# Kernel tuning notes

Measured on AMD Instinct MI355X. Metric: run time of the kernel, lower is better.

Reference implementation:

```python
"""Hybrid chunk-causal streaming-encoder block (Hymba-style parallel head groups).

One trunk layer (DEPTH = 1), over all SEQ positions at once:
  mod  = SiLU(c) @ W_ada + b_ada -> adaLN (shift, scale, gate) for the mixer and the FFN sub-layer
  h    = RMSNorm(x) * (1 + scale) + shift
  P    = h @ W_in  (single combined input projection; columns partitioned as
         [conv B | conv C | conv h | MLA q-latent | MLA kv-latent | MLA rotary key])
  conv group : B * causal_depthwise_conv3(C * h_conv)           (D_MODEL/2 channels, 8 groups)
  MLA group  : multi-head latent attention, low-rank q and kv, decoupled rotary key,
               block-causal chunk mask (CHUNK = 64), swept in 128-query blocks
  x    = x + gate * W_out(concat(groupRMS(conv), groupRMS(MLA)))
  h2   = RMSNorm(x) * (1 + scale2) + shift2
  x    = x + gate2 * PEER(h2)   (product-key retrieval over 128^2 single-neuron experts)
  y    = RMSNorm(x)

Inputs: x (BATCH, SEQ, D_MODEL) f32, c (BATCH, D_MODEL) f32, per-layer weights with leading DEPTH axis.
Output: (BATCH, SEQ, D_MODEL).
"""
import jax, jax.numpy as jnp
from jax import lax
import numpy as np

D_MODEL = 2048
BATCH = 4
SEQ = 2048
DEPTH = 1

CHUNK = 64
Q_BLOCK = 128
D_CONV = D_MODEL // 2
CONV_GROUPS = 8
CONV_K = 3
QK_NOPE = 128
QK_ROPE = 64
V_HEAD = 128
MLA_HEADS = (D_MODEL // 2) // V_HEAD
D_ATTN_OUT = MLA_HEADS * V_HEAD
Q_LORA = D_MODEL // 4
KV_LORA = D_MODEL // 4
ROPE_THETA = 10000.0
D_MIX = D_CONV + D_ATTN_OUT
IN_SPLIT_SIZES = (D_CONV, D_CONV, D_CONV, Q_LORA, KV_LORA, QK_ROPE)
IN_COLS = sum(IN_SPLIT_SIZES)
PEER_HEADS = 8
PEER_N_KEYS = 128
PEER_N_EXPERTS = PEER_N_KEYS * PEER_N_KEYS
PEER_QDIM = 256
PEER_TOPK = 16
PEER_TOKEN_BLOCK = 128
N_MOD = 6
EPS = 1e-6
NEG_INF = -1e30


def rms_norm(x, g):
    x32 = x.astype(jnp.float32)
    y = x32 * lax.rsqrt(jnp.mean(x32 * x32, axis=-1, keepdims=True) + EPS)
    return (y * g.astype(jnp.float32)).astype(x.dtype)


def group_rms_norm(x, g, n_groups):
    shp = x.shape
    xg = x.reshape(shp[:-1] + (n_groups, shp[-1] // n_groups)).astype(jnp.float32)
    y = xg * lax.rsqrt(jnp.mean(xg * xg, axis=-1, keepdims=True) + EPS)
    return (y.reshape(shp) * g.astype(jnp.float32)).astype(x.dtype)


def rope_tables(seq, dim):
    inv = 1.0 / (ROPE_THETA ** (jnp.arange(0, dim, 2, dtype=jnp.float32) / dim))
    ang = jnp.arange(seq, dtype=jnp.float32)[:, None] * inv[None, :]
    return jnp.cos(ang), jnp.sin(ang)


def apply_rope(x, cos, sin):
    x32 = x.astype(jnp.float32)
    x1, x2 = jnp.split(x32, 2, axis=-1)
    out = jnp.concatenate([x1 * cos - x2 * sin, x2 * cos + x1 * sin], axis=-1)
    return out.astype(x.dtype)


def short_conv_mixer(b_gate, c_gate, h, conv_w):
    z = c_gate * h
    seq = z.shape[1]
    zp = jnp.pad(z, ((0, 0), (CONV_K - 1, 0), (0, 0)))
    y = conv_w[0] * zp[:, 0:seq]
    for k in range(1, CONV_K):
        y = y + conv_w[k] * zp[:, k:k + seq]
    return b_gate * y


def mla_attention(q_lat, kv_lat, k_rope_raw, g_q_lat, w_uq, g_kv_lat, w_ukv):
    bsz, seq, _ = q_lat.shape
    q = (rms_norm(q_lat, g_q_lat) @ w_uq).reshape(bsz, seq, MLA_HEADS, QK_NOPE + QK_ROPE)
    q_nope, q_rope = q[..., :QK_NOPE], q[..., QK_NOPE:]
    kv = (rms_norm(kv_lat, g_kv_lat) @ w_ukv).reshape(bsz, seq, MLA_HEADS, QK_NOPE + V_HEAD)
    k_nope, v = kv[..., :QK_NOPE], kv[..., QK_NOPE:]
    cos, sin = rope_tables(seq, QK_ROPE)
    q_rope = apply_rope(q_rope, cos[None, :, None, :], sin[None, :, None, :])
    k_rope = apply_rope(k_rope_raw, cos[None], sin[None])
    scale = (QK_NOPE + QK_ROPE) ** -0.5
    chunk_id = jnp.arange(seq) // CHUNK
    outs = []
    for blk in range(seq // Q_BLOCK):
        q0, q1 = blk * Q_BLOCK, (blk + 1) * Q_BLOCK
        s = (jnp.einsum('bqhd,bkhd->bhqk', q_nope[:, q0:q1], k_nope[:, :q1])
             + jnp.einsum('bqhr,bkr->bhqk', q_rope[:, q0:q1], k_rope[:, :q1])).astype(jnp.float32) * scale
        mask = chunk_id[None, :q1] <= chunk_id[q0:q1, None]
        s = jnp.where(mask, s, NEG_INF)
        p = jax.nn.softmax(s, axis=-1).astype(v.dtype)
        outs.append(jnp.einsum('bhqk,bkhd->bqhd', p, v[:, :q1]))
    o = jnp.concatenate(outs, axis=1)
    return o.reshape(bsz, seq, D_ATTN_OUT)


def peer_ffn(h, w_q, sub_keys, u_tab, v_tab):
    bsz, seq, d = h.shape
    q = (h @ w_q).reshape(bsz, seq, PEER_HEADS, 2, PEER_QDIM // 2)
    scores = jnp.einsum('bshpd,hpnd->bshpn', q, sub_keys).astype(jnp.float32)
    top_v, top_i = lax.top_k(scores, PEER_TOPK)
    cand = top_v[..., 0, :, None] + top_v[..., 1, None, :]
    cand = cand.reshape(bsz, seq, PEER_HEADS, PEER_TOPK * PEER_TOPK)
    best_v, best_i = lax.top_k(cand, PEER_TOPK)
    i1 = jnp.take_along_axis(top_i[..., 0, :], best_i // PEER_TOPK, axis=-1)
    i2 = jnp.take_along_axis(top_i[..., 1, :], best_i % PEER_TOPK, axis=-1)
    expert = i1 * PEER_N_KEYS + i2
    gate = jax.nn.softmax(best_v, axis=-1).astype(h.dtype)
    n_sel = PEER_HEADS * PEER_TOPK
    n_blk = (bsz * seq) // PEER_TOKEN_BLOCK
    hb = h.reshape(n_blk, PEER_TOKEN_BLOCK, d)
    eb = expert.reshape(n_blk, PEER_TOKEN_BLOCK, n_sel)
    gb = gate.reshape(n_blk, PEER_TOKEN_BLOCK, n_sel)

    def token_block(args):
        hx, ids, g = args
        u = u_tab[ids]
        a = jnp.einsum('td,tnd->tn', hx, u)
        act = jax.nn.gelu(a, approximate=False) * g
        return jnp.einsum('tn,tnd->td', act, v_tab[ids])

    out = lax.map(token_block, (hb, eb, gb))
    return out.reshape(bsz, seq, d)


def setup_inputs(seed: int = 0) -> dict:
    key = jax.random.key(seed)
    ks = jax.random.split(key, 20)
    f32 = jnp.float32
    nrm = lambda k, shape, s: jax.random.normal(k, shape, f32) * s
    gain = lambda k, shape: 1.0 + 0.02 * jax.random.normal(k, shape, f32)
    L = DEPTH
    return {
        'x': jax.random.normal(ks[0], (BATCH, SEQ, D_MODEL), f32),
        'c': jax.random.normal(ks[1], (BATCH, D_MODEL), f32),
        'w_ada': nrm(ks[2], (L, D_MODEL, N_MOD * D_MODEL), 0.5 * D_MODEL ** -0.5),
        'b_ada': nrm(ks[3], (L, N_MOD * D_MODEL), 0.02),
        'g_norm_mix': gain(ks[4], (L, D_MODEL)),
        'w_in': nrm(ks[5], (L, D_MODEL, IN_COLS), D_MODEL ** -0.5),
        'conv_w': nrm(ks[6], (L, CONV_K, D_CONV), CONV_K ** -0.5),
        'g_q_lat': gain(ks[7], (L, Q_LORA)),
        'w_uq': nrm(ks[8], (L, Q_LORA, MLA_HEADS * (QK_NOPE + QK_ROPE)), Q_LORA ** -0.5),
        'g_kv_lat': gain(ks[9], (L, KV_LORA)),
        'w_ukv': nrm(ks[10], (L, KV_LORA, MLA_HEADS * (QK_NOPE + V_HEAD)), KV_LORA ** -0.5),
        'g_out_conv': gain(ks[11], (L, D_CONV)),
        'g_out_attn': gain(ks[12], (L, D_ATTN_OUT)),
        'w_out': nrm(ks[13], (L, D_MIX, D_MODEL), D_MIX ** -0.5),
        'g_norm_ffn': gain(ks[14], (L, D_MODEL)),
        'peer_w_q': nrm(ks[15], (L, D_MODEL, PEER_HEADS * PEER_QDIM), D_MODEL ** -0.5),
        'peer_sub_keys': nrm(ks[16], (L, PEER_HEADS, 2, PEER_N_KEYS, PEER_QDIM // 2), (PEER_QDIM // 2) ** -0.5),
        'peer_u': nrm(ks[17], (L, PEER_N_EXPERTS, D_MODEL), D_MODEL ** -0.5),
        'peer_v': nrm(ks[18], (L, PEER_N_EXPERTS, D_MODEL), PEER_HEADS ** -0.5),
        'g_final': gain(ks[19], (D_MODEL,)),
    }


def reference(x, c, w_ada, b_ada, g_norm_mix, w_in, conv_w, g_q_lat, w_uq, g_kv_lat, w_ukv,
              g_out_conv, g_out_attn, w_out, g_norm_ffn, peer_w_q, peer_sub_keys, peer_u, peer_v, g_final):
    split_at = np.cumsum(IN_SPLIT_SIZES)[:-1].tolist()
    c_act = jax.nn.silu(c)
    for l in range(DEPTH):
        mod = c_act @ w_ada[l] + b_ada[l]
        sh_m, sc_m, gt_m, sh_f, sc_f, gt_f = [m[:, None, :] for m in jnp.split(mod, N_MOD, axis=-1)]
        h = rms_norm(x, g_norm_mix[l]) * (1 + sc_m) + sh_m
        proj = h @ w_in[l]
        b_g, c_g, h_c, q_lat, kv_lat, k_rope_raw = jnp.split(proj, split_at, axis=-1)
        conv_out = short_conv_mixer(b_g, c_g, h_c, conv_w[l])
        attn_out = mla_attention(q_lat, kv_lat, k_rope_raw, g_q_lat[l], w_uq[l],
                                 g_kv_lat[l], w_ukv[l])
        merged = jnp.concatenate([group_rms_norm(conv_out, g_out_conv[l], CONV_GROUPS),
                                  group_rms_norm(attn_out, g_out_attn[l], MLA_HEADS)], axis=-1)
        x = x + gt_m * (merged @ w_out[l])
        h2 = rms_norm(x, g_norm_ffn[l]) * (1 + sc_f) + sh_f
        x = x + gt_f * peer_ffn(h2, peer_w_q[l], peer_sub_keys[l], peer_u[l], peer_v[l])
    return rms_norm(x, g_final)
```

## Files before the change

### kernel.hip

```cpp
#include <hip/hip_runtime.h>
#include <cstdio>
#include <cstdint>

#ifndef N_LAUNCH_PER_PHASE
#define N_LAUNCH_PER_PHASE 0
#endif

#define DI __device__ __forceinline__
typedef unsigned short u16;
typedef __attribute__((ext_vector_type(8))) short bf16x8;
typedef __attribute__((ext_vector_type(16))) float f32x16;
typedef __attribute__((ext_vector_type(2))) __bf16 bf2_t;
typedef __attribute__((ext_vector_type(2))) float f2_t;
typedef __attribute__((ext_vector_type(4))) unsigned u32x4;
typedef __attribute__((ext_vector_type(2))) unsigned u32x2;
#define MFMA(a, b, c) __builtin_amdgcn_mfma_f32_32x32x16_bf16((a), (b), (c), 0, 0, 0)

constexpr int T_ = 8192, D_ = 2048, S_ = 2048;
constexpr int INC = 4160;
constexpr float EPS = 1e-6f;
constexpr int NPH = 13;

constexpr size_t al256(size_t x) { return (x + 255) & ~(size_t)255; }
constexpr size_t WS_BAR = 0;
// ... 275 lines not shown
    }
  amax = wave_max(amax);
  const float sc = amax > 0.f ? 127.f / amax : 0.f;
  if (lane == 0) scales[row] = amax * (1.f / 127.f);
#pragma unroll
  for (int j = 0; j < 2; ++j) {
    unsigned d[4];
#pragma unroll
    for (int q = 0; q < 4; ++q) { const float4 t = v[j * 4 + q]; d[q] = pack_i8x4(t.x * sc, t.y * sc, t.z * sc, t.w * sc); }
    *(uint4*)(dst + (size_t)row * 2048 + 1024 * j + lane * 16) = make_uint4(d[0], d[1], d[2], d[3]);
  }
}

DI void mod_item(const Params& p, int item, char* smem) {
  float* cact = (float*)(smem + 16);
  float* red = cact + 4 * 512;
  const int t = threadIdx.x;
  const int cgi = item % 192, ksp = item / 192, kbase = ksp * 512;
  const float* c = p.in[1]; const float* W = p.in[2];
  float* mod = (float*)(p.ws + WS_MODP);
  __syncthreads();
  for (int i = t; i < 4 * 512; i += 256) { float v = c[(i >> 9) * 2048 + kbase + (i & 511)]; cact[i] = v / (1.f + __expf(-v)); }
  __syncthreads();
  const int cq = t & 15, kl = t >> 4, c0 = cgi * 64;
  float acc[4][4];
#pragma unroll
  for (int b = 0; b < 4; ++b)
#pragma unroll
    for (int j = 0; j < 4; ++j) acc[b][j] = 0.f;
  const float* wp = W + (size_t)(kbase + kl) * 12288 + c0 + cq * 4;
#pragma unroll 8
  for (int i = 0; i < 32; ++i) {
    const int k = kl + 16 * i;
    float4 w4 = *(const float4*)(wp + (size_t)i * 16 * 12288);
#pragma unroll
    for (int b = 0; b < 4; ++b) {
      const float a = cact[b * 512 + k];
      acc[b][0] += a * w4.x; acc[b][1] += a * w4.y; acc[b][2] += a * w4.z; acc[b][3] += a * w4.w;
    }
  }
#pragma unroll
  for (int b = 0; b < 4; ++b)
#pragma unroll
    for (int j = 0; j < 4; ++j) red[(kl * 16 + cq) * 17 + b * 4 + j] = acc[b][j];
  __syncthreads();
  {
    const int b = t >> 6, col = t & 63, q = col >> 2, j = col & 3;
    float s = 0.f;
#pragma unroll
    for (int k2 = 0; k2 < 16; ++k2) s += red[(k2 * 16 + q) * 17 + b * 4 + j];
    mod[(size_t)ksp * 49152 + b * 12288 + c0 + col] = s;
  }
}

constexpr int P0_MOD = 768;
constexpr int P0_TIN = 32 * 65, P0_TUQ = 8 * 24, P0_TUKV = 8 * 32, P0_TOUT = 32 * 32, P0_TWQ = 32 * 32;
constexpr int P0_SK = 32, P0_UV = 0, P0_ROPE = 32;
DI void phase0(const Params& p, char* smem) {
  constexpr int o1 = P0_MOD, o2 = o1 + P0_TIN, o3 = o2 + P0_TUQ, o4 = o3 + P0_TUKV, o5 = o4 + P0_TOUT, o6 = o5 + P0_TWQ, o7 = o6 + P0_SK, o8 = o7 + P0_UV, o9 = o8 + P0_UV, o10 = o9 + P0_ROPE;
  for (int it = blockIdx.x; it < o10; it += gridDim.x) {
    if (it < o1) mod_item(p, it, smem);
    else if (it < o2) { int j = it - o1; transpose_item(p.in[5], INC, 2048, nullptr, (u16*)(p.ws + WS_WINT), j / 65, j % 65, smem); }
    else if (it < o3) { int j = it - o2; transpose_item(p.in[8], 1536, 512, p.in[7], (u16*)(p.ws + WS_WUQT), j / 24, j % 24, smem); }
    else if (it < o4) { int j = it - o3; transpose_item(p.in[10], 2048, 512, p.in[9], (u16*)(p.ws + WS_WUKVT), j / 32, j % 32, smem); }
    else if (it < o5) { int j = it - o4; int tk = j / 32; transpose_item(p.in[13], 2048, 2048, tk < 16 ? p.in[11] : p.in[12] - 1024, (u16*)(p.ws + WS_WOUTT), tk, j % 32, smem); }
    else if (it < o6) { int j = it - o5; transpose_item(p.in[15], 2048, 2048, nullptr, (u16*)(p.ws + WS_WQT), j / 32, j % 32, smem); }
    else if (it < o7) convert_item(p.in[16], (u16*)(p.ws + WS_SK), (size_t)(it - o6) * 8192);
    else if (it < o8) fp8_rows_item(p.in[17], (unsigned char*)(p.ws + WS_U), (float*)(p.ws + WS_USC), it - o7);
    else if (it < o9) fp8_rows_item(p.in[18], (unsigned char*)(p.ws + WS_V), (float*)(p.ws + WS_VSC), it - o8);
    else {
      float2* rope = (float2*)(p.ws + WS_ROPE);
      const int base = (it - o9) * 2048;
      for (int e = threadIdx.x; e < 2048; e += 256) {
        const int idx = base + e, pos = idx >> 5, j = idx & 31;
        const float inv = 1.0f / powf(10000.0f, (float)(2 * j) / 64.0f);
        const float ang = (float)pos * inv;
        rope[idx] = make_float2(cosf(ang), sinf(ang));
      }
    }
  }
}

template <bool Q8>
DI void norm_rows(const float* __restrict__ X, const float* __restrict__ g, const float* mod, int bstride, u16* __restrict__ out, unsigned char* __restrict__ outq, float* __restrict__ qscale) {
  const int lane = threadIdx.x & 63, w = threadIdx.x >> 6;
  for (int row = blockIdx.x * 4 + w; row < T_; row += gridDim.x * 4) {
    const float* xr = X + (size_t)row * D_;
    float4 v[8];
    float ss = 0.f;
#pragma unroll
    for (int j = 0; j < 8; ++j) { v[j] = *(const float4*)(xr + j * 256 + lane * 4); ss += v[j].x * v[j].x + v[j].y * v[j].y + v[j].z * v[j].z + v[j].w * v[j].w; }
    ss = wave_sum(ss);
    const float rstd = rsqrtf(ss * (1.f / D_) + EPS);
    const int b = row >> 11;
    const float* sh = mod + b * bstride;
    const float* sc = sh + 2048;
    float amax = 0.f;
#pragma unroll
    for (int j = 0; j < 8; ++j) {
      const int d = j * 256 + lane * 4;
      const float4 gg = *(const float4*)(g + d), s4 = *(const float4*)(sc + d), h4 = *(const float4*)(sh + d);
      const float o0 = v[j].x * rstd * gg.x * (1.f + s4.x) + h4.x;
      const float o1 = v[j].y * rstd * gg.y * (1.f + s4.y) + h4.y;
      const float o2 = v[j].z * rstd * gg.z * (1.f + s4.z) + h4.z;
      const float o3 = v[j].w * rstd * gg.w * (1.f + s4.w) + h4.w;
      *(uint2*)(out + (size_t)row * D_ + d) = make_uint2(pk2(o0, o1), pk2(o2, o3));
      if (Q8) { v[j] = make_float4(o0, o1, o2, o3); amax = fmaxf(amax, fmaxf(fmaxf(fabsf(o0), fabsf(o1)), fmaxf(fabsf(o2), fabsf(o3)))); }
    }
    if (Q8) {
      amax = wave_max(amax);
      const float qs = amax > 0.f ? 127.f / amax : 0.f;
      if (lane == 0) qscale[row] = amax * (1.f / 127.f);
#pragma unroll
      for (int j = 0; j < 8; ++j) *(unsigned*)(outq + (size_t)row * D_ + j * 256 + lane * 4) = pack_i8x4(v[j].x * qs, v[j].y * qs, v[j].z * qs, v[j].w * qs);
    }
  }
}
DI void phase1(const Params& p, char* smem) {
  const float* mp = (const float*)(p.ws + WS_MODP); float* mod = (float*)(p.ws + WS_MOD); const float* bias = p.in[3];
  for (int i = blockIdx.x * 256 + threadIdx.x; i < 49152; i += gridDim.x * 256)
    mod[i] = ((mp[i] + mp[49152 + i]) + mp[2 * 49152 + i]) + mp[3 * 49152 + i] + bias[i % 12288];
  float* lm = (float*)(smem + 16);
  __syncthreads();
  for (int i = threadIdx.x; i < 4 * 4096; i += 256) {
    const int b = i >> 12, c = i & 4095, src = b * 12288 + c;
    lm[i] = ((mp[src] + mp[49152 + src]) + mp[2 * 49152 + src]) + mp[3 * 49152 + src] + bias[c];
  }
  __syncthreads();
  norm_rows<false>(p.in[0], p.in[4], lm, 4096, (u16*)(p.ws + WS_H), nullptr, nullptr);
}

constexpr int CTR_TILE = 3520, CTR_CHUNK = 3584;
DI int grab(unsigned* ctr, char* smem) {
  __syncthreads();
  if (threadIdx.x == 0) *(volatile unsigned*)(smem + 8) = atomicAdd(ctr, 1u);
  __syncthreads();
  return (int)*(volatile unsigned*)(smem + 8);
}
DI void uv_chunk(const Params& p, int c) {
#pragma unroll 1
  for (int i = 0; i < 4; ++i) {
    const int item = c * 4 + i;
    if (item < 4096) i8_rows_item(p.in[17], (unsigned char*)(p.ws + WS_U), (float*)(p.ws + WS_USC), item);
    else fp8_rows_item(p.in[18], (unsigned char*)(p.ws + WS_V), (float*)(p.ws + WS_VSC), item - 4096);
  }
}
DI void phase2(const Params& p, char* smem) {
  const u16* H = (const u16*)(p.ws + WS_H); const u16* W = (const u16*)(p.ws + WS_WINT); u16* P = (u16*)(p.ws + WS_P); float* SSQ = (float*)(p.ws + WS_SSQ);
  unsigned* ctr = (unsigned*)(p.ws + WS_BAR);
  if (blockIdx.x & 1) {
#pragma unroll 1
    for (int q = 0; q < 4; ++q) { const int c = grab(ctr + CTR_CHUNK, smem); if (c < 2048) uv_chunk(p, c); }
  }
  for (;;) {
    const int it = grab(ctr + CTR_TILE, smem);
    if (it >= 64 * 33) break;
    const int tn = it / 64, tm = it % 64;
    gemm_tile<true>(H, D_, W, D_, D_, tm * 128, tn * 128, smem, [&](f32x16 (&acc)[2][2], int mb, int nb, int r, int hi) __attribute__((always_inline)) {
      if (nb >= INC) return;
#pragma unroll
      for (int mi = 0; mi < 2; ++mi)
#pragma unroll
        for (int ni = 0; ni < 2; ++ni)
#pragma unroll
          for (int g = 0; g < 4; ++g) {
            const int row = mb + mi * 32 + r, col = nb + ni * 32 + hi * 4 + 8 * g;
            *(uint2*)(P + (size_t)row * INC + col) = make_uint2(pk2(acc[mi][ni][4 * g], acc[mi][ni][4 * g + 1]), pk2(acc[mi][ni][4 * g + 2], acc[mi][ni][4 * g + 3]));
          }
      if (nb >= 3072 && nb < 4096) {
#pragma unroll
        for (int mi = 0; mi < 2; ++mi) {
          float ss = 0.f;
#pragma unroll
          for (int ni = 0; ni < 2; ++ni)
#pragma unroll
            for (int i = 0; i < 16; ++i) ss += acc[mi][ni][i] * acc[mi][ni][i];
          ss += __shfl_xor(ss, 32);
          if (hi == 0) SSQ[(size_t)(mb + mi * 32 + r) * 16 + ((nb - 3072) >> 6)] = ss;
        }
      }
    });
  }
  for (;;) {
    const int c = grab(ctr + CTR_CHUNK, smem);
    if (c >= 2048) break;
    uv_chunk(p, c);
  }
}

DI void phase3(const Params& p, char* smem) {
  const u16* P = (const u16*)(p.ws + WS_P);
  u16* Q = (u16*)(p.ws + WS_Q); u16* Kb = (u16*)(p.ws + WS_K); u16* VT = (u16*)(p.ws + WS_VT); u16* MG = (u16*)(p.ws + WS_MG);
  const float2* rope = (const float2*)(p.ws + WS_ROPE); const float* SSQ = (const float*)(p.ws + WS_SSQ);
  float* rs = (float*)(smem + 16 + 2 * 2 * 128 * 72 * 2);
  constexpr int NQ = 64 * 12, NKV = 64 * 16, NKR = 1024, NCV = 1024;
  const float qscale = 0.07216878364870322f * 1.4426950408889634f;
  for (int it = blockIdx.x; it < NQ + NKV + NKR + NCV; it += gridDim.x) {
    if (it < NQ) {
      const int tn = it / 64, tm = it % 64;
      __syncthreads();
      if (threadIdx.x < 128) { const float4* sp = (const float4*)(SSQ + (size_t)(tm * 128 + threadIdx.x) * 16); const float4 a = sp[0], b = sp[1]; rs[threadIdx.x] = rsqrtf((((a.x + a.y) + (a.z + a.w)) + ((b.x + b.y) + (b.z + b.w))) * (1.f / 512.f) + EPS); }
      gemm_tile<true>(P + 3072, INC, (const u16*)(p.ws + WS_WUQT), 512, 512, tm * 128, tn * 128, smem, [&](f32x16 (&acc)[2][2], int mb, int nb, int r, int hi) __attribute__((always_inline)) {
        const bool is_rope = ((nb >> 6) % 3) == 2;
#pragma unroll
        for (int mi = 0; mi < 2; ++mi) {
          const int row = mb + mi * 32 + r;
          const float sc = rs[row - tm * 128] * qscale;
          const int pos = row & (S_ - 1);
#pragma unroll
          for (int g = 0; g < 4; ++g) {
            const int j = hi * 4 + 8 * g;
            float a0[4], a1[4];
#pragma unroll
            for (int e = 0; e < 4; ++e) { a0[e] = acc[mi][0][4 * g + e] * sc; a1[e] = acc[mi][1][4 * g + e] * sc; }
            if (is_rope) {
#pragma unroll
              for (int e = 0; e < 4; ++e) {
                const float2 cs = rope[pos * 32 + j + e];
                const float x1 = a0[e], x2 = a1[e];
                a0[e] = x1 * cs.x - x2 * cs.y; a1[e] = x2 * cs.x + x1 * cs.y;
              }
            }
            *(uint2*)(Q + (size_t)row * 1536 + nb + j) = make_uint2(pk2(a0[0], a0[1]), pk2(a0[2], a0[3]));
            *(uint2*)(Q + (size_t)row * 1536 + nb + 32 + j) = make_uint2(pk2(a1[0], a1[1]), pk2(a1[2], a1[3]));
          }
        }
      });
    } else if (it < NQ + NKV) {
      const int j2 = it - NQ, tn = j2 / 64, tm = j2 % 64;
      __syncthreads();
      if (threadIdx.x < 128) { const float4* sp = (const float4*)(SSQ + (size_t)(tm * 128 + threadIdx.x) * 16 + 8); const float4 a = sp[0], b = sp[1]; rs[threadIdx.x] = rsqrtf((((a.x + a.y) + (a.z + a.w)) + ((b.x + b.y) + (b.z + b.w))) * (1.f / 512.f) + EPS); }
      const int head = tn >> 1;
      if ((tn & 1) == 0) {
        gemm_tile<true>(P + 3584, INC, (const u16*)(p.ws + WS_WUKVT), 512, 512, tm * 128, tn * 128, smem, [&](f32x16 (&acc)[2][2], int mb, int nb, int r, int hi) __attribute__((always_inline)) {
#pragma unroll
          for (int mi = 0; mi < 2; ++mi) {
            const int row = mb + mi * 32 + r;
            const float sc = rs[row - tm * 128];
#pragma unroll
            for (int ni = 0; ni < 2; ++ni)
#pragma unroll
              for (int g = 0; g < 4; ++g) {
                const int d = (nb & 127) + ni * 32 + hi * 4 + 8 * g;
                *(uint2*)(Kb + (size_t)row * 1536 + head * 192 + d) = make_uint2(pk2(acc[mi][ni][4 * g] * sc, acc[mi][ni][4 * g + 1] * sc), pk2(acc[mi][ni][4 * g + 2] * sc, acc[mi][ni][4 * g + 3] * sc));
              }
          }
        });
      } else {
        gemm_tile<false>(P + 3584, INC, (const u16*)(p.ws + WS_WUKVT), 512, 512, tm * 128, tn * 128, smem, [&](f32x16 (&acc)[2][2], int mb, int nb, int r, int hi) __attribute__((always_inline)) {
#pragma unroll
          for (int mi = 0; mi < 2; ++mi)
#pragma unroll
            for (int g = 0; g < 4; ++g) {
              const int row0 = mb + mi * 32 + hi * 4 + 8 * g;
              const float s0 = rs[row0 - tm * 128], s1 = rs[row0 + 1 - tm * 128], s2 = rs[row0 + 2 - tm * 128], s3 = rs[row0 + 3 - tm * 128];
              const int b = row0 >> 11, t = row0 & (S_ - 1);
#pragma unroll
              for (int ni = 0; ni < 2; ++ni) {
                const int d = (nb & 127) + ni * 32 + r;
                *(uint2*)(VT + ((size_t)((b * 8 + head) * 128 + d)) * S_ + t) = make_uint2(pk2(acc[mi][ni][4 * g] * s0, acc[mi][ni][4 * g + 1] * s1), pk2(acc[mi][ni][4 * g + 2] * s2, acc[mi][ni][4 * g + 3] * s3));
              }
            }
        });
      }
    } else if (it < NQ + NKV + NKR) {
      const int j2 = it - NQ - NKV;
      const int row = j2 * 8 + (threadIdx.x >> 5), j = threadIdx.x & 31, pos = row & (S_ - 1);
      const float x1 = bflo((unsigned)P[(size_t)row * INC + 4096 + j]), x2 = bflo((unsigned)P[(size_t)row * INC + 4096 + 32 + j]);
      const float2 cs = rope[pos * 32 + j];
      const float o1 = x1 * cs.x - x2 * cs.y, o2 = x2 * cs.x + x1 * cs.y;
      const u16 b1 = (u16)(pk2(o1, 0.f) & 0xffffu), b2 = (u16)(pk2(o2, 0.f) & 0xffffu);
#pragma unroll
      for (int h = 0; h < 8; ++h) { Kb[(size_t)row * 1536 + h * 192 + 128 + j] = b1; Kb[(size_t)row * 1536 + h * 192 + 160 + j] = b2; }
    } else {
      const int j2 = it - NQ - NKV - NKR;
      const int wi = j2 * 4 + (threadIdx.x >> 6), lane = threadIdx.x & 63;
      const int g = wi & 7, run = wi >> 3;
      const int row0 = run * 16, t0 = row0 & (S_ - 1);
      const int ch = g * 128 + lane * 2;
      const float* cw = p.in[6];
// ... 126 lines not shown
          for (int g = 0; g < 4; ++g) {
            const int d = dt * 32 + hi * 4 + 8 * g;
            *(uint2*)(MG + qrow * D_ + 1024 + h * 128 + d) = make_uint2(pk2(O[dt][4 * g] * rstd, O[dt][4 * g + 1] * rstd), pk2(O[dt][4 * g + 2] * rstd, O[dt][4 * g + 3] * rstd));
          }
      }
    }
  }
}

DI void phase5(const Params& p, char* smem) {
  const u16* MG = (const u16*)(p.ws + WS_MG); const u16* W = (const u16*)(p.ws + WS_WOUTT);
  const float* X = p.in[0]; const float* mod = (const float*)(p.ws + WS_MOD); float* X1 = (float*)(p.ws + WS_X1);
  for (int it = blockIdx.x; it < 64 * 16; it += gridDim.x) {
    const int tn = it / 64, tm = it % 64;
    gemm_tile<true>(MG, D_, W, D_, D_, tm * 128, tn * 128, smem, [&](f32x16 (&acc)[2][2], int mb, int nb, int r, int hi) __attribute__((always_inline)) {
#pragma unroll
      for (int mi = 0; mi < 2; ++mi) {
        const int row = mb + mi * 32 + r, b = row >> 11;
        const float* gt = mod + b * 12288 + 2 * 2048;
#pragma unroll
        for (int ni = 0; ni < 2; ++ni)
#pragma unroll
          for (int g = 0; g < 4; ++g) {
            const int col = nb + ni * 32 + hi * 4 + 8 * g;
            const float4 xv = *(const float4*)(X + (size_t)row * D_ + col), gv = *(const float4*)(gt + col);
            float4 o;
            o.x = xv.x + gv.x * acc[mi][ni][4 * g]; o.y = xv.y + gv.y * acc[mi][ni][4 * g + 1]; o.z = xv.z + gv.z * acc[mi][ni][4 * g + 2]; o.w = xv.w + gv.w * acc[mi][ni][4 * g + 3];
            *(float4*)(X1 + (size_t)row * D_ + col) = o;
          }
      }
    });
  }
}

DI void phase7(const Params& p, char* smem) {
  const u16* H2 = (const u16*)(p.ws + WS_H); const u16* W = (const u16*)(p.ws + WS_WQT); u16* PQ = (u16*)(p.ws + WS_P);
  for (int it = blockIdx.x; it < 64 * 16; it += gridDim.x) {
    const int tn = it / 64, tm = it % 64;
    gemm_tile<true>(H2, D_, W, D_, D_, tm * 128, tn * 128, smem, [&](f32x16 (&acc)[2][2], int mb, int nb, int r, int hi) __attribute__((always_inline)) {
#pragma unroll
      for (int mi = 0; mi < 2; ++mi)
#pragma unroll
        for (int ni = 0; ni < 2; ++ni)
#pragma unroll
          for (int g = 0; g < 4; ++g) {
            const int row = mb + mi * 32 + r, col = nb + ni * 32 + hi * 4 + 8 * g;
            *(uint2*)(PQ + (size_t)row * D_ + col) = make_uint2(pk2(acc[mi][ni][4 * g], acc[mi][ni][4 * g + 1]), pk2(acc[mi][ni][4 * g + 2], acc[mi][ni][4 * g + 3]));
          }
    });
  }
}

DI unsigned f2ord(float v) { unsigned u = __float_as_uint(v); return u ^ ((unsigned)((int)u >> 31) | 0x80000000u); }
#define TOPK_INSERT(keys, x) { _Pragma("unroll") for (int _j = 0; _j < 16; ++_j) { const unsigned _h = max(keys[_j], x); x = min(keys[_j], x); keys[_j] = _h; } }
DI void phase8(const Params& p, char* smem) {
  const u16* PQ = (const u16*)(p.ws + WS_P); const u16* SK = (const u16*)(p.ws + WS_SK);
  int* IDS = (int*)(p.ws + WS_IDS); float* GATE = (float*)(p.ws + WS_GATE);
  float* sc = (float*)(smem + 16);
  const int tid = threadIdx.x, lane = tid & 63, w = tid >> 6, r = lane & 31, hi = lane >> 5;
  for (int it = blockIdx.x; it < 128 * 8; it += gridDim.x) {
    const int h = it & 7, tile = it >> 3;
    const int pp = w >> 1, rh = w & 1;
    __syncthreads();
    {
      f32x16 acc[4];
#pragma unroll
      for (int nt = 0; nt < 4; ++nt)
#pragma unroll
        for (int i = 0; i < 16; ++i) acc[nt][i] = 0.f;
      const u16* ap = PQ + (size_t)(tile * 64 + rh * 32 + r) * D_ + h * 256 + pp * 128 + hi * 8;
      const u16* bp = SK + ((size_t)(h * 2 + pp) * 128 + r) * 128 + hi * 8;
#pragma unroll
      for (int ks = 0; ks < 8; ++ks) {
        const bf16x8 af = *(const bf16x8*)(ap + ks * 16);
#pragma unroll
        for (int nt = 0; nt < 4; ++nt) { const bf16x8 bf = *(const bf16x8*)(bp + nt * 32 * 128 + ks * 16); acc[nt] = MFMA(af, bf, acc[nt]); }
      }
#pragma unroll
      for (int nt = 0; nt < 4; ++nt)
#pragma unroll
        for (int i = 0; i < 16; ++i) sc[(pp * 64 + rh * 32 + hi * 4 + (i & 3) + 8 * (i >> 2)) * 129 + nt * 32 + r] = acc[nt][i];
    }
    __syncthreads();
    if (tid < 128) {
      float* row = sc + tid * 129;
      unsigned keys[16];
#pragma unroll
      for (int j = 0; j < 16; ++j) keys[j] = 0u;
#pragma unroll 4
      for (int n = 0; n < 128; ++n) {
        unsigned x = (f2ord(row[n]) & 0xFFFFFF80u) | (unsigned)(127 - n);
        TOPK_INSERT(keys, x);
      }
      float vals[16];
#pragma unroll
      for (int j = 0; j < 16; ++j) vals[j] = row[127 - (keys[j] & 127u)];
#pragma unroll
      for (int j = 0; j < 16; ++j) { row[j] = vals[j]; row[16 + j] = __int_as_float((int)(127 - (keys[j] & 127u))); }
    }
    __syncthreads();
    if (tid < 64) {
      const float* ra = sc + tid * 129; const float* rb = sc + (64 + tid) * 129;
      float a[16], bq[16];
#pragma unroll
      for (int j = 0; j < 16; ++j) { a[j] = ra[j]; bq[j] = rb[j]; }
      unsigned keys[16];
#pragma unroll
      for (int j = 0; j < 16; ++j) keys[j] = 0u;
#pragma unroll
      for (int i = 0; i < 16; ++i)
#pragma unroll
        for (int j = 0; j < 16; ++j)
          if ((i + 1) * (j + 1) <= 16) {
            unsigned x = (f2ord(a[i] + bq[j]) & 0xFFFFFF00u) | (unsigned)(255 - (i * 16 + j));
            TOPK_INSERT(keys, x);
          }
      float bv[16]; int ex[16];
      float mx = -1e30f;
#pragma unroll
      for (int q = 0; q < 16; ++q) {
        const int flat = 255 - (int)(keys[q] & 255u), i = flat >> 4, j = flat & 15;
        bv[q] = ra[i] + rb[j];
        ex[q] = __float_as_int(ra[16 + i]) * 128 + __float_as_int(rb[16 + j]);
        mx = fmaxf(mx, bv[q]);
      }
      float sum = 0.f;
#pragma unroll
      for (int q = 0; q < 16; ++q) { bv[q] = __expf(bv[q] - mx); sum += bv[q]; }
      const float inv = 1.f / sum;
      const size_t o = (size_t)(tile * 64 + tid) * 128 + h * 16;
#pragma unroll
      for (int q = 0; q < 16; q += 4) {
        *(int4*)(IDS + o + q) = make_int4(ex[q], ex[q + 1], ex[q + 2], ex[q + 3]);
        *(float4*)(GATE + o + q) = make_float4(bv[q] * inv, bv[q + 1] * inv, bv[q + 2] * inv, bv[q + 3] * inv);
      }
    }
  }
}

constexpr int CTR_UQ = 4096, CTR_VQ = 4608;
DI f2_t cvt8lo(unsigned w) { return __builtin_amdgcn_cvt_pk_f32_fp8(w, false); }
DI f2_t cvt8hi(unsigned w) { return __builtin_amdgcn_cvt_pk_f32_fp8(w, true); }
template <class F>
DI void xcd_queue(unsigned* ctrs, int nchunks, char* smem, F&& f) {
  const int x0 = (int)(xb_xcc_id() & 7u);
#pragma unroll 1
  for (int k = 0; k < 8; ++k) {
    const int s = (x0 + k) & 7;
    for (;;) { const int c = grab(ctrs + 64 * s, smem); if (c >= nchunks) break; f(s, c); }
  }
}
DI void wave_lds_sync() { asm volatile("s_waitcnt lgkmcnt(0)" ::: "memory"); __builtin_amdgcn_wave_barrier(); }

DI void phase9(const Params& p, char* smem, int rep) {
  const unsigned char* H2Q = (const unsigned char*)(p.ws + WS_H2Q); const unsigned char* U8 = (const unsigned char*)(p.ws + WS_U);
  const int* IDS = (const int*)(p.ws + WS_IDS); int* PA = (int*)(p.ws + WS_PA);
  const int lane = threadIdx.x & 63, w = threadIdx.x >> 6, g = lane >> 4, l15 = lane & 15;
  const int b3 = (lane >> 3) & 1, b2 = (lane >> 2) & 1, b1 = (lane >> 1) & 1, b0 = lane & 1;
  int* lw = (int*)(smem + 16) + w * 256;
  xcd_queue((unsigned*)(p.ws + WS_BAR) + CTR_UQ + rep * 8, 512, smem, [&](int s, int c) __attribute__((always_inline)) {
#pragma unroll 1
    for (int t = 0; t < 4; ++t) {
      const int tok = __builtin_amdgcn_readfirstlane(c * 16 + w * 4 + t);
      const int i0 = IDS[(size_t)tok * 128 + lane], i1 = IDS[(size_t)tok * 128 + 64 + lane];
      const u32x4 hq = *(const u32x4*)(H2Q + (size_t)tok * D_ + s * 256 + l15 * 16);
      wave_lds_sync();
      lw[(lane & 3) * 32 + (lane >> 2)] = i0;
      lw[(lane & 3) * 32 + 16 + (lane >> 2)] = i1;
      wave_lds_sync();
      const unsigned char* ub = U8 + s * 256 + l15 * 16;
#pragma unroll
      for (int batch = 0; batch < 2; ++batch) {
        int ida[16];
#pragma unroll
        for (int q = 0; q < 4; ++q) { const int4 v = *(const int4*)(lw + g * 32 + batch * 16 + q * 4); ida[q * 4] = v.x; ida[q * 4 + 1] = v.y; ida[q * 4 + 2] = v.z; ida[q * 4 + 3] = v.w; }
        u32x4 rows[16];
#pragma unroll
        for (int k = 0; k < 16; ++k) rows[k] = *(const u32x4*)(ub + (size_t)ida[k] * 2048);
        int part[16];
#pragma unroll
        for (int k = 0; k < 16; ++k) {
// ... 54 lines not shown
#pragma unroll
      for (int batch = 0; batch < 2; ++batch) {
        int ida[16]; float aa[16];
#pragma unroll
        for (int q = 0; q < 4; ++q) {
          const int4 v = *(const int4*)(lw + g * 32 + batch * 16 + q * 4); ida[q * 4] = v.x; ida[q * 4 + 1] = v.y; ida[q * 4 + 2] = v.z; ida[q * 4 + 3] = v.w;
          const float4 f = *(const float4*)(lf + g * 32 + batch * 16 + q * 4); aa[q * 4] = f.x; aa[q * 4 + 1] = f.y; aa[q * 4 + 2] = f.z; aa[q * 4 + 3] = f.w;
        }
        u32x4 rows[16];
#pragma unroll
        for (int k = 0; k < 16; ++k) rows[k] = *(const u32x4*)(vb + (size_t)ida[k] * 2048);
#pragma unroll
        for (int k = 0; k < 16; ++k) {
          const f2_t a2 = {aa[k], aa[k]};
#pragma unroll
          for (int d = 0; d < 4; ++d) { const unsigned ww = rows[k][d]; o[2 * d] += a2 * cvt8lo(ww); o[2 * d + 1] += a2 * cvt8hi(ww); }
        }
      }
      float ov[16];
#pragma unroll
      for (int d = 0; d < 4; ++d) { ov[4 * d] = o[2 * d].x; ov[4 * d + 1] = o[2 * d].y; ov[4 * d + 2] = o[2 * d + 1].x; ov[4 * d + 3] = o[2 * d + 1].y; }
      float q8[8], q4[4];
#pragma unroll
      for (int k = 0; k < 8; ++k) q8[k] = (b5 ? ov[8 + k] : ov[k]) + __shfl_xor(b5 ? ov[k] : ov[8 + k], 32);
#pragma unroll
      for (int k = 0; k < 4; ++k) q4[k] = (b4 ? q8[4 + k] : q8[k]) + __shfl_xor(b4 ? q8[k] : q8[4 + k], 16);
      *(uint2*)(OUTP + (size_t)tok * D_ + s * 256 + l15 * 16 + 8 * b5 + 4 * b4) = make_uint2(pk2(q4[0], q4[1]), pk2(q4[2], q4[3]));
    }
  });
}

DI void phase12(const Params& p) {
  const float* X1 = (const float*)(p.ws + WS_X1); const u16* OUTP = (const u16*)(p.ws + WS_OUTP);
  const float* mod = (const float*)(p.ws + WS_MOD); const float* gfin = p.in[19];
  const int lane = threadIdx.x & 63, w = threadIdx.x >> 6;
  for (int row = blockIdx.x * 4 + w; row < T_; row += gridDim.x * 4) {
    const float* gt = mod + (row >> 11) * 12288 + 5 * 2048;
    float4 v[8];
    float ss = 0.f;
#pragma unroll
    for (int j = 0; j < 8; ++j) {
      const int d = j * 256 + lane * 4;
      const float4 xv = *(const float4*)(X1 + (size_t)row * D_ + d), gv = *(const float4*)(gt + d);
      const uint2 ob = *(const uint2*)(OUTP + (size_t)row * D_ + d);
      const float4 ov = make_float4(bflo(ob.x), bfhi(ob.x), bflo(ob.y), bfhi(ob.y));
      v[j] = make_float4(xv.x + gv.x * ov.x, xv.y + gv.y * ov.y, xv.z + gv.z * ov.z, xv.w + gv.w * ov.w);
      ss += v[j].x * v[j].x + v[j].y * v[j].y + v[j].z * v[j].z + v[j].w * v[j].w;
    }
    ss = wave_sum(ss);
    const float rstd = rsqrtf(ss * (1.f / D_) + EPS);
#pragma unroll
    for (int j = 0; j < 8; ++j) {
      const int d = j * 256 + lane * 4;
      const float4 gv = *(const float4*)(gfin + d);
      *(float4*)(p.out + (size_t)row * D_ + d) = make_float4(v[j].x * rstd * gv.x, v[j].y * rstd * gv.y, v[j].z * rstd * gv.z, v[j].w * rstd * gv.w);
    }
  }
}

__global__ void __launch_bounds__(256, 2) mega(Params p) {
  extern __shared__ __attribute__((aligned(16))) char smem[];
  XcdBarrier xb;
  const bool multi = (p.ph_hi - p.ph_lo) > 1;
  if (multi) {
    if (threadIdx.x == 0) *(uint4*)smem = make_uint4(0u, 0u, 0u, 0u);
    __syncthreads();
    xb = xcd_barrier_post((unsigned*)(p.ws + WS_BAR), (volatile LAS unsigned*)smem);
  }
#ifndef PHMASK
#define PHMASK 0x1fff
#endif
#ifndef REPMASK
#define REPMASK 0
#endif
  int rep = 0;
#define RUN_PHASE(n, call) if (p.ph_lo <= (n) && (n) < p.ph_hi) { \
    if ((n) > p.ph_lo) { xcd_barrier(xb); } \
    if (PHMASK & (1 << (n))) { call; if (REPMASK & (1 << (n))) { xcd_barrier(xb); rep = 1; call; rep = 0; } } }
  RUN_PHASE(0, phase0(p, smem))
  RUN_PHASE(1, phase1(p, smem))
#ifdef BARX
  for (int i = 0; i < BARX; ++i) xcd_barrier(xb);
#endif
  RUN_PHASE(2, phase2(p, smem))
  RUN_PHASE(3, phase3(p, smem))
  RUN_PHASE(4, phase4(p, smem))
  RUN_PHASE(5, phase5(p, smem))
  RUN_PHASE(6, norm_rows<true>((const float*)(p.ws + WS_X1), p.in[14], (const float*)(p.ws + WS_MOD) + 3 * 2048, 12288, (u16*)(p.ws + WS_H), (unsigned char*)(p.ws + WS_H2Q), (float*)(p.ws + WS_HSC)))
  RUN_PHASE(7, phase7(p, smem))
  RUN_PHASE(8, phase8(p, smem))
  RUN_PHASE(9, phase9(p, smem, rep))
  RUN_PHASE(10, phase10(p))
  RUN_PHASE(11, phase11(p, smem, rep))
  RUN_PHASE(12, phase12(p))
}

extern "C" void kernel_launch(void* const* d_in, const int* in_sizes, int n_in, void* d_out, int out_size, void* d_ws, size_t ws_size, hipStream_t stream) {
  static int grid = 0;
  if (grid == 0) {
    if (n_in != 20 || ws_size < WS_END) { fprintf(stderr, "kernel_launch: unexpected n_in %d / ws_size %zu (need %zu)\n", n_in, ws_size, (size_t)WS_END); grid = -1; return; }
    int dev = 0, cus = 0, per_cu = 0;
    hipGetDevice(&dev);
    hipDeviceGetAttribute(&cus, hipDeviceAttributeMultiprocessorCount, dev);
    hipFuncSetAttribute((const void*)mega, hipFuncAttributeMaxDynamicSharedMemorySize, LDS_BYTES);
    hipOccupancyMaxActiveBlocksPerMultiprocessor(&per_cu, (const void*)mega, 256, LDS_BYTES);
    if (per_cu < 1) { fprintf(stderr, "kernel_launch: occupancy query says %d\n", per_cu); per_cu = 1; }
    if (per_cu > 2) per_cu = 2;
    grid = cus * per_cu;
    fprintf(stderr, "kernel_launch: grid %d (%d per CU)\n", grid, per_cu);
  }
  if (grid < 0) return;
  Params p{};
  for (int i = 0; i < 20; ++i) p.in[i] = (const float*)d_in[i];
  p.out = (float*)d_out; p.ws = (char*)d_ws;
#if N_LAUNCH_PER_PHASE
  p.coop = 0;
  for (int ph = 0; ph < NPH; ++ph) {
    p.ph_lo = ph; p.ph_hi = ph + 1;
    hipLaunchKernelGGL(mega, dim3(grid), dim3(256), LDS_BYTES, stream, p);
  }
#else
  hipMemsetAsync((char*)d_ws + WS_BAR, 0, WS_MOD, stream);
  p.coop = 0; p.ph_lo = 0; p.ph_hi = NPH;
  void* args[] = {&p};
  hipError_t e = hipLaunchCooperativeKernel((const void*)mega, dim3(grid), dim3(256), args, LDS_BYTES, stream);
  if (e != hipSuccess) fprintf(stderr, "cooperative launch failed: %s (grid %d)\n", hipGetErrorString(e), grid);
#endif
}
```

Baseline: 1.244 ms.

## Statically schedule phase-2 tiles, move rope-key GEMM to phase 3, split PEER top-k

Phase 1 gives each block a contiguous row range, so it only stages the modulation vector for one batch in LDS instead of all four. Phase 2 replaces the atomic work-stealing counters with static strided assignment and drops the last N-tile column (the rotary-key columns). Phase 3 recomputes that rotary-key tile on 64 blocks with rope applied directly in the epilogue, while the other blocks take the projection items. The PEER sub-key top-k is split across two half-rows of threads and merged through LDS. Static scheduling gives up load balancing, and the rope tile now sits on the phase-3 critical path.

```diff
diff --git a/kernel.hip b/kernel.hip
--- a/kernel.hip
+++ b/kernel.hip
@@ -381,9 +381,10 @@
 }
 
 template <bool Q8>
-DI void norm_rows(const float* __restrict__ X, const float* __restrict__ g, const float* mod, int bstride, u16* __restrict__ out, unsigned char* __restrict__ outq, float* __restrict__ qscale) {
+DI void norm_rows(const float* __restrict__ X, const float* __restrict__ g, const float* mod, int bstride, u16* __restrict__ out, unsigned char* __restrict__ outq, float* __restrict__ qscale,
+                  int row_start, int row_step, int row_end) {
   const int lane = threadIdx.x & 63, w = threadIdx.x >> 6;
-  for (int row = blockIdx.x * 4 + w; row < T_; row += gridDim.x * 4) {
+  for (int row = row_start + w; row < row_end; row += row_step) {
     const float* xr = X + (size_t)row * D_;
     float4 v[8];
     float ss = 0.f;
@@ -419,14 +420,15 @@
   const float* mp = (const float*)(p.ws + WS_MODP); float* mod = (float*)(p.ws + WS_MOD); const float* bias = p.in[3];
   for (int i = blockIdx.x * 256 + threadIdx.x; i < 49152; i += gridDim.x * 256)
     mod[i] = ((mp[i] + mp[49152 + i]) + mp[2 * 49152 + i]) + mp[3 * 49152 + i] + bias[i % 12288];
+  const int rpb = T_ / (int)gridDim.x, row0 = (int)blockIdx.x * rpb, bb = row0 >> 11;
   float* lm = (float*)(smem + 16);
   __syncthreads();
-  for (int i = threadIdx.x; i < 4 * 4096; i += 256) {
-    const int b = i >> 12, c = i & 4095, src = b * 12288 + c;
-    lm[i] = ((mp[src] + mp[49152 + src]) + mp[2 * 49152 + src]) + mp[3 * 49152 + src] + bias[c];
-  }
-  __syncthreads();
-  norm_rows<false>(p.in[0], p.in[4], lm, 4096, (u16*)(p.ws + WS_H), nullptr, nullptr);
+  for (int c = threadIdx.x; c < 4096; c += 256) {
+    const int src = bb * 12288 + c;
+    lm[c] = ((mp[src] + mp[49152 + src]) + mp[2 * 49152 + src]) + mp[3 * 49152 + src] + bias[c];
+  }
+  __syncthreads();
+  norm_rows<false>(p.in[0], p.in[4], lm, 0, (u16*)(p.ws + WS_H), nullptr, nullptr, row0, 4, row0 + rpb);
 }
 
 constexpr int CTR_TILE = 3520, CTR_CHUNK = 3584;
@@ -444,19 +446,14 @@
     else fp8_rows_item(p.in[18], (unsigned char*)(p.ws + WS_V), (float*)(p.ws + WS_VSC), item - 4096);
   }
 }
-DI void phase2(const Params& p, char* smem) {
+DI void phase2(const Params& p, char* smem, int rep) {
   const u16* H = (const u16*)(p.ws + WS_H); const u16* W = (const u16*)(p.ws + WS_WINT); u16* P = (u16*)(p.ws + WS_P); float* SSQ = (float*)(p.ws + WS_SSQ);
-  unsigned* ctr = (unsigned*)(p.ws + WS_BAR);
-  if (blockIdx.x & 1) {
-#pragma unroll 1
-    for (int q = 0; q < 4; ++q) { const int c = grab(ctr + CTR_CHUNK, smem); if (c < 2048) uv_chunk(p, c); }
-  }
-  for (;;) {
-    const int it = grab(ctr + CTR_TILE, smem);
-    if (it >= 64 * 33) break;
+  (void)rep;
+  const bool odd = (blockIdx.x & 1) != 0;
+  if (odd) for (int c = blockIdx.x; c < 2048; c += gridDim.x) uv_chunk(p, c);
+  for (int it = blockIdx.x; it < 64 * 32; it += gridDim.x) {
     const int tn = it / 64, tm = it % 64;
     gemm_tile<true>(H, D_, W, D_, D_, tm * 128, tn * 128, smem, [&](f32x16 (&acc)[2][2], int mb, int nb, int r, int hi) __attribute__((always_inline)) {
-      if (nb >= INC) return;
 #pragma unroll
       for (int mi = 0; mi < 2; ++mi)
 #pragma unroll
@@ -466,7 +463,7 @@
             const int row = mb + mi * 32 + r, col = nb + ni * 32 + hi * 4 + 8 * g;
             *(uint2*)(P + (size_t)row * INC + col) = make_uint2(pk2(acc[mi][ni][4 * g], acc[mi][ni][4 * g + 1]), pk2(acc[mi][ni][4 * g + 2], acc[mi][ni][4 * g + 3]));
           }
-      if (nb >= 3072 && nb < 4096) {
+      if (nb >= 3072) {
 #pragma unroll
         for (int mi = 0; mi < 2; ++mi) {
           float ss = 0.f;
@@ -480,11 +477,7 @@
       }
     });
   }
-  for (;;) {
-    const int c = grab(ctr + CTR_CHUNK, smem);
-    if (c >= 2048) break;
-    uv_chunk(p, c);
-  }
+  if (!odd) for (int c = blockIdx.x; c < 2048; c += gridDim.x) uv_chunk(p, c);
 }
 
 DI void phase3(const Params& p, char* smem) {
@@ -494,7 +487,35 @@
   float* rs = (float*)(smem + 16 + 2 * 2 * 128 * 72 * 2);
   constexpr int NQ = 64 * 12, NKV = 64 * 16, NKR = 1024, NCV = 1024;
   const float qscale = 0.07216878364870322f * 1.4426950408889634f;
-  for (int it = blockIdx.x; it < NQ + NKV + NKR + NCV; it += gridDim.x) {
+  const int G = (int)gridDim.x, bid = (int)blockIdx.x;
+  if (bid < 64) {
+    for (int tm = bid; tm < 64; tm += 64) {
+      gemm_tile<true>((const u16*)(p.ws + WS_H), D_, (const u16*)(p.ws + WS_WINT), D_, D_, tm * 128, 4096, smem, [&](f32x16 (&acc)[2][2], int mb, int nb, int r, int hi) __attribute__((always_inline)) {
+        if (nb != 4096) return;
+#pragma unroll
+        for (int mi = 0; mi < 2; ++mi) {
+          const int row = mb + mi * 32 + r, pos = row & (S_ - 1);
+#pragma unroll
+          for (int g = 0; g < 4; ++g) {
+            const int j = hi * 4 + 8 * g;
+            float a0[4], a1[4];
+#pragma unroll
+            for (int e = 0; e < 4; ++e) {
+              const float2 cs = rope[pos * 32 + j + e];
+              const float x1 = acc[mi][0][4 * g + e], x2 = acc[mi][1][4 * g + e];
+              a0[e] = x1 * cs.x - x2 * cs.y; a1[e] = x2 * cs.x + x1 * cs.y;
+            }
+            const uint2 lo = make_uint2(pk2(a0[0], a0[1]), pk2(a0[2], a0[3])), hi2 = make_uint2(pk2(a1[0], a1[1]), pk2(a1[2], a1[3]));
+#pragma unroll
+            for (int h = 0; h < 8; ++h) { *(uint2*)(Kb + (size_t)row * 1536 + h * 192 + 128 + j) = lo; *(uint2*)(Kb + (size_t)row * 1536 + h * 192 + 160 + j) = hi2; }
+          }
+        }
+      });
+    }
+  }
+  const int t_begin = bid < 64 ? NQ + NKV : bid - 64, t_step = G - 64;
+  for (int itx = 0; itx < 2; ++itx)
+  for (int it = (itx == 0 ? t_begin : NQ + NKV + NKR + bid); it < (itx == 0 ? NQ + NKV : NQ + NKV + NKR + NCV); it += (itx == 0 ? t_step : G)) {
     if (it < NQ) {
       const int tn = it / 64, tm = it % 64;
       __syncthreads();
@@ -787,21 +808,33 @@
         for (int i = 0; i < 16; ++i) sc[(pp * 64 + rh * 32 + hi * 4 + (i & 3) + 8 * (i >> 2)) * 129 + nt * 32 + r] = acc[nt][i];
     }
     __syncthreads();
-    if (tid < 128) {
-      float* row = sc + tid * 129;
+    {
+      const int rowi = tid & 127, half = tid >> 7;
+      float* row = sc + rowi * 129;
+      unsigned* mk = (unsigned*)(smem + 16 + 128 * 129 * 4);
       unsigned keys[16];
 #pragma unroll
       for (int j = 0; j < 16; ++j) keys[j] = 0u;
 #pragma unroll 4
-      for (int n = 0; n < 128; ++n) {
+      for (int n2 = 0; n2 < 64; ++n2) {
+        const int n = half * 64 + n2;
         unsigned x = (f2ord(row[n]) & 0xFFFFFF80u) | (unsigned)(127 - n);
         TOPK_INSERT(keys, x);
       }
-      float vals[16];
-#pragma unroll
-      for (int j = 0; j < 16; ++j) vals[j] = row[127 - (keys[j] & 127u)];
-#pragma unroll
-      for (int j = 0; j < 16; ++j) { row[j] = vals[j]; row[16 + j] = __int_as_float((int)(127 - (keys[j] & 127u))); }
+      if (half == 1) {
+#pragma unroll
+        for (int j = 0; j < 16; ++j) mk[j * 128 + rowi] = keys[j];
+      }
+      __syncthreads();
+      if (half == 0) {
+#pragma unroll
+        for (int j = 0; j < 16; ++j) { unsigned x = mk[j * 128 + rowi]; TOPK_INSERT(keys, x); }
+        float vals[16];
+#pragma unroll
+        for (int j = 0; j < 16; ++j) vals[j] = row[127 - (keys[j] & 127u)];
+#pragma unroll
+        for (int j = 0; j < 16; ++j) { row[j] = vals[j]; row[16 + j] = __int_as_float((int)(127 - (keys[j] & 127u))); }
+      }
     }
     __syncthreads();
     if (tid < 64) {
@@ -1022,11 +1055,11 @@
 #ifdef BARX
   for (int i = 0; i < BARX; ++i) xcd_barrier(xb);
 #endif
-  RUN_PHASE(2, phase2(p, smem))
+  RUN_PHASE(2, phase2(p, smem, rep))
   RUN_PHASE(3, phase3(p, smem))
   RUN_PHASE(4, phase4(p, smem))
   RUN_PHASE(5, phase5(p, smem))
-  RUN_PHASE(6, norm_rows<true>((const float*)(p.ws + WS_X1), p.in[14], (const float*)(p.ws + WS_MOD) + 3 * 2048, 12288, (u16*)(p.ws + WS_H), (unsigned char*)(p.ws + WS_H2Q), (float*)(p.ws + WS_HSC)))
+  RUN_PHASE(6, norm_rows<true>((const float*)(p.ws + WS_X1), p.in[14], (const float*)(p.ws + WS_MOD) + 3 * 2048, 12288, (u16*)(p.ws + WS_H), (unsigned char*)(p.ws + WS_H2Q), (float*)(p.ws + WS_HSC), (int)blockIdx.x * 4, (int)gridDim.x * 4, T_))
   RUN_PHASE(7, phase7(p, smem))
   RUN_PHASE(8, phase8(p, smem))
   RUN_PHASE(9, phase9(p, smem, rep))
```

Result: no change. 1.226 ms (-1.5%).
